# Optimization experiments

Hardware: AMD Instinct MI355X
Metric: run time of the kernel (lower is better)

The kernel has to match this reference:

```python
"""Two-layer interleaved hybrid decoder trunk (causal).

Layer i uses token mixer (i mod 2): even layers run a chunked causal gMLP
spatial-gating unit, odd layers run MoBA block-sparse attention. In every
layer the token mixer runs side by side with 4 cross-attention heads into a
fixed memory of 256 tokens. Both head groups read ONE combined input
projection and their outputs are concatenated and sent through ONE output
projection. Every layer ends with a gated MLP that has a causal depthwise
convolution (width 3) between the up-projection and the activation.

Inputs : x (BATCH, SEQ, D_MODEL) float32, mem (BATCH, 256, D_MODEL) float32,
         plus learned parameters.
Output : (BATCH, SEQ, D_MODEL)
"""
import jax, jax.numpy as jnp
from jax import lax

D_MODEL = 1024
BATCH = 2
SEQ = 16384
DEPTH = 2

HEAD_DIM = 64
N_MEM_TOKENS = 256
N_MEM_HEADS = 4
MEM_WIDTH = N_MEM_HEADS * HEAD_DIM
MIX_WIDTH = D_MODEL
MIXER_WIDTH = MIX_WIDTH - MEM_WIDTH
CHUNK = 128
GMLP_GROUP_DIM = 128
GMLP_GROUPS = MIXER_WIDTH // GMLP_GROUP_DIM
MOBA_HEADS = MIXER_WIDTH // HEAD_DIM
MOBA_BLOCK = 256
MOBA_TOPK = 3
Q_SUB = 64
D_FF = ((8 * D_MODEL // 3 + 127) // 128) * 128
CONV_WIDTH = 3
N_A_LAYERS = (DEPTH + 1) // 2
N_B_LAYERS = DEPTH // 2
EPS = 1e-6
NEG = -1e30


def rms_norm(x, g):
    xf = x.astype(jnp.float32)
    y = xf * lax.rsqrt(jnp.mean(xf * xf, axis=-1, keepdims=True) + EPS)
    return (y * g.astype(jnp.float32)).astype(x.dtype)


def mem_cross_attention(q_m, k_m, v_m, g_q):
    B, S, _ = q_m.shape
    q = rms_norm(q_m.reshape(B, S, N_MEM_HEADS, HEAD_DIM), g_q)
    s = jnp.einsum('bshd,bmhd->bhsm', q, k_m).astype(jnp.float32) * (HEAD_DIM ** -0.5)
    p = jax.nn.softmax(s, axis=-1).astype(v_m.dtype)
    o = jnp.einsum('bhsm,bmhd->bshd', p, v_m)
    return o.reshape(B, S, MEM_WIDTH)


def gmlp_spatial_gating(p_mix, g_sgu, w_s, b_s):
    B, S, _ = p_mix.shape
    z = jax.nn.gelu(p_mix)
    u = z[..., :MIXER_WIDTH]
    v = rms_norm(z[..., MIXER_WIDTH:], g_sgu)
    v = v.reshape(B, S // CHUNK, CHUNK, GMLP_GROUPS, GMLP_GROUP_DIM)
    w_causal = w_s * jnp.tril(jnp.ones((CHUNK, CHUNK), w_s.dtype))
    mixed = jnp.einsum('gts,bcsgd->bctgd', w_causal, v) + b_s.T[:, :, None]
    return u * mixed.reshape(B, S, MIXER_WIDTH)


def moba_attention(q, k, v):
    B, H, S, Dh = q.shape
    nb = -(-S // MOBA_BLOCK)
    pad = nb * MOBA_BLOCK - S
    k_blk = jnp.pad(k, ((0, 0), (0, 0), (0, pad), (0, 0))).reshape(B, H, nb, MOBA_BLOCK, Dh)
    v_blk = jnp.pad(v, ((0, 0), (0, 0), (0, pad), (0, 0))).reshape(B, H, nb, MOBA_BLOCK, Dh)
    k_mean = jnp.mean(k_blk.astype(jnp.float32), axis=3)
    gate = jnp.einsum('bhsd,bhnd->bhsn', q.astype(jnp.float32), k_mean)
    q_block = jnp.arange(S) // MOBA_BLOCK
    past = jnp.arange(nb)[None, :] < q_block[:, None]
    gate = jnp.where(past, gate, NEG)
    n_sel = min(MOBA_TOPK, nb)
    _, sel = lax.top_k(gate, n_sel)

    n_sub = S // Q_SUB
    def to_sub(a):
        return jnp.moveaxis(a.reshape((B, H, n_sub, Q_SUB) + a.shape[3:]), 2, 0)
    q_s = to_sub(q)
    sel_s = to_sub(sel)
    t0 = jnp.arange(n_sub, dtype=jnp.int32) * Q_SUB
    b_idx = jnp.arange(B)[:, None, None]
    h_idx = jnp.arange(H)[None, :, None]
    scale = Dh ** -0.5

    def step(args):
        qb, sb, t = args
        own = t // MOBA_BLOCK
        idx = sb.reshape(B, H, Q_SUB * n_sel)
        k_sel = k_blk[b_idx, h_idx, idx].reshape(B, H, Q_SUB, n_sel, MOBA_BLOCK, Dh)
        v_sel = v_blk[b_idx, h_idx, idx].reshape(B, H, Q_SUB, n_sel, MOBA_BLOCK, Dh)
        k_own = lax.dynamic_index_in_dim(k_blk, own, axis=2, keepdims=False)
        v_own = lax.dynamic_index_in_dim(v_blk, own, axis=2, keepdims=False)
        s_sel = jnp.einsum('bhqd,bhqjkd->bhqjk', qb, k_sel).astype(jnp.float32) * scale
        valid = jnp.arange(n_sel) < own
        s_sel = jnp.where(valid[:, None], s_sel, NEG)
        s_own = jnp.einsum('bhqd,bhkd->bhqk', qb, k_own).astype(jnp.float32) * scale
        q_pos = t + jnp.arange(Q_SUB)
        k_pos = own * MOBA_BLOCK + jnp.arange(MOBA_BLOCK)
        s_own = jnp.where(k_pos[None, :] <= q_pos[:, None], s_own, NEG)
        s_all = jnp.concatenate([s_sel.reshape(B, H, Q_SUB, n_sel * MOBA_BLOCK), s_own], axis=-1)
        p = jax.nn.softmax(s_all, axis=-1).astype(v.dtype)
        p_sel = p[..., :n_sel * MOBA_BLOCK].reshape(B, H, Q_SUB, n_sel, MOBA_BLOCK)
        p_own = p[..., n_sel * MOBA_BLOCK:]
        return (jnp.einsum('bhqjk,bhqjkd->bhqd', p_sel, v_sel)
                + jnp.einsum('bhqk,bhkd->bhqd', p_own, v_own))

    out = lax.map(step, (q_s, sel_s, t0))
    return jnp.moveaxis(out, 0, 2).reshape(B, H, S, Dh)


def conv_gated_ffn(xn, w_up, conv_w, conv_b, w_down):
    h = xn @ w_up
    def shift(a, n):
        return jnp.pad(a[:, :-n], ((0, 0), (n, 0), (0, 0)))
    h = conv_w[2] * h + conv_w[1] * shift(h, 1) + conv_w[0] * shift(h, 2) + conv_b
    gate, val = h[..., :D_FF], h[..., D_FF:]
    return (jax.nn.gelu(gate) * val) @ w_down


def setup_inputs(seed: int = 0) -> dict:
    key = jax.random.key(seed)
    ks = jax.random.split(key, 24)
    f32 = jnp.float32
    def nrm(k, shape, fan_in):
        return jax.random.normal(k, shape, f32) * (fan_in ** -0.5)
    def gain(k, shape):
        return 1.0 + 0.01 * jax.random.normal(k, shape, f32)
    return {
        'x': jax.random.normal(ks[0], (BATCH, SEQ, D_MODEL), f32),
        'mem': jax.random.normal(ks[1], (BATCH, N_MEM_TOKENS, D_MODEL), f32),
        'g_mix': gain(ks[2], (DEPTH, D_MODEL)),
        'g_ffn': gain(ks[3], (DEPTH, D_MODEL)),
        'w_in_a': nrm(ks[4], (N_A_LAYERS, D_MODEL, 2 * MIXER_WIDTH + MEM_WIDTH), D_MODEL),
        'w_out_a': nrm(ks[5], (N_A_LAYERS, MIX_WIDTH, D_MODEL), MIX_WIDTH),
        'g_sgu': gain(ks[6], (N_A_LAYERS, MIXER_WIDTH)),
        'w_s': nrm(ks[7], (N_A_LAYERS, GMLP_GROUPS, CHUNK, CHUNK), CHUNK),
        'b_s': gain(ks[8], (N_A_LAYERS, GMLP_GROUPS, CHUNK)),
        'w_in_b': nrm(ks[9], (N_B_LAYERS, D_MODEL, 3 * MIXER_WIDTH + MEM_WIDTH), D_MODEL),
        'w_out_b': nrm(ks[10], (N_B_LAYERS, MIX_WIDTH, D_MODEL), MIX_WIDTH),
        'g_q_b': gain(ks[11], (N_B_LAYERS, HEAD_DIM)),
        'g_k_b': gain(ks[12], (N_B_LAYERS, HEAD_DIM)),
        'g_mem': gain(ks[13], (D_MODEL,)),
        'w_mem_kv': nrm(ks[14], (D_MODEL, 2 * MEM_WIDTH), D_MODEL),
        'g_km': gain(ks[15], (HEAD_DIM,)),
        'g_qm': gain(ks[16], (DEPTH, HEAD_DIM)),
        'w_up': nrm(ks[17], (DEPTH, D_MODEL, 2 * D_FF), D_MODEL),
        'conv_w': nrm(ks[18], (DEPTH, CONV_WIDTH, 2 * D_FF), CONV_WIDTH),
        'conv_b': 0.01 * jax.random.normal(ks[19], (DEPTH, 2 * D_FF), f32),
        'w_down': nrm(ks[20], (DEPTH, D_FF, D_MODEL), D_FF),
    }


def reference(x, mem, g_mix, g_ffn, w_in_a, w_out_a, g_sgu, w_s, b_s,
              w_in_b, w_out_b, g_q_b, g_k_b, g_mem, w_mem_kv, g_km, g_qm,
              w_up, conv_w, conv_b, w_down):
    B, S, _ = x.shape
    kv = rms_norm(mem, g_mem) @ w_mem_kv
    k_m = rms_norm(kv[..., :MEM_WIDTH].reshape(B, N_MEM_TOKENS, N_MEM_HEADS, HEAD_DIM), g_km)
    v_m = kv[..., MEM_WIDTH:].reshape(B, N_MEM_TOKENS, N_MEM_HEADS, HEAD_DIM)

    h = x
    for i in range(DEPTH):
        xn = rms_norm(h, g_mix[i])
        j = i // 2
        if i % 2 == 0:
            p = xn @ w_in_a[j]
            y_mix = gmlp_spatial_gating(p[..., :2 * MIXER_WIDTH], g_sgu[j], w_s[j], b_s[j])
            y_mem = mem_cross_attention(p[..., 2 * MIXER_WIDTH:], k_m, v_m, g_qm[i])
            w_out = w_out_a[j]
        else:
            p = xn @ w_in_b[j]
            def heads(a, g):
                return rms_norm(a.reshape(B, S, MOBA_HEADS, HEAD_DIM), g).transpose(0, 2, 1, 3)
            q = heads(p[..., :MIXER_WIDTH], g_q_b[j])
            k = heads(p[..., MIXER_WIDTH:2 * MIXER_WIDTH], g_k_b[j])
            v = p[..., 2 * MIXER_WIDTH:3 * MIXER_WIDTH].reshape(B, S, MOBA_HEADS, HEAD_DIM).transpose(0, 2, 1, 3)
            o = moba_attention(q, k, v)
            y_mix = o.transpose(0, 2, 1, 3).reshape(B, S, MIXER_WIDTH)
            y_mem = mem_cross_attention(p[..., 3 * MIXER_WIDTH:], k_m, v_m, g_qm[i])
            w_out = w_out_b[j]
        h = h + jnp.concatenate([y_mix, y_mem], axis=-1) @ w_out
        h = h + conv_gated_ffn(rms_norm(h, g_ffn[i]), w_up[i], conv_w[i], conv_b[i], w_down[i])
    return h
```

## Files before the change

kernel.hip:

```cpp
#include <hip/hip_runtime.h>
#include <cstdio>
#include <cstdint>

#ifndef MK_ONE_LAUNCH
#define MK_ONE_LAUNCH 1
#endif

#define LAS __attribute__((address_space(3)))
#define GAS __attribute__((address_space(1)))
typedef unsigned short f16_t;
typedef _Float16 h16x8 __attribute__((ext_vector_type(8)));
typedef _Float16 h16x4 __attribute__((ext_vector_type(4)));
typedef _Float16 h16x2 __attribute__((ext_vector_type(2)));
typedef float f32x4 __attribute__((ext_vector_type(4)));
typedef float f32x2 __attribute__((ext_vector_type(2)));
typedef unsigned u32x4 __attribute__((ext_vector_type(4)));
typedef unsigned u32x2 __attribute__((ext_vector_type(2)));
typedef GAS unsigned gu32;

constexpr int BATCH = 2, SEQ = 16384, DM = 1024, M = BATCH * SEQ;
constexpr int MIXW = 768, MEMW = 256, NA = 2 * MIXW + MEMW  , NB = 3 * MIXW + MEMW  ;
constexpr int FF = 2816, FF2 = 5632, NMEM = 256, HD = 64;
constexpr int CHUNK = 128, NGRP = 6, MOBA_H = 12, MOBA_BLK = 256, NBLK = SEQ / MOBA_BLK  ;
constexpr float EPS = 1e-6f;
// ... 812 lines not shown
                    acc[dt] = __builtin_amdgcn_mfma_f32_16x16x32_f16(cat8(lo, hi), bf, acc[dt], 0, 0, 0);
                }
            }
            const float bias = bsp[g * CHUNK + t];
#pragma unroll
            for (int pr = 0; pr < 4; ++pr) { const int dt0 = 2 * pr, col = g * 128 + pair16_dim(G, dt0);
                u32x2 xa, xb; xa.x = pkh(acc[dt0][0] + bias, acc[dt0][1] + bias); xa.y = pkh(acc[dt0][2] + bias, acc[dt0][3] + bias);
                xb.x = pkh(acc[dt0 + 1][0] + bias, acc[dt0 + 1][1] + bias); xb.y = pkh(acc[dt0 + 1][2] + bias, acc[dt0 + 1][3] + bias);
                const h16x8 m8 = __builtin_bit_cast(h16x8, pair16(xa, xb));
                *(h16x8*)(Y + (size_t)row * DM + col) = ur[pr] * m8; }
        }
        __syncthreads();
        if (DO_X) xattn_chunk<false>(F, a, chunk, P, NA, 2 * MIXW, a.in[16], Y);
    }
}

__device__ __forceinline__ void moba_load_q(const f16_t* qrow, int G, float maxgk, h16x8& q0, h16x8& q1, float& mb) {
    const h16x8 r0v = *(const h16x8*)(qrow + 8 * G), r1v = *(const h16x8*)(qrow + 32 + 8 * G);
    float q[16], n2 = 0.f;
#pragma unroll
    for (int j = 0; j < 8; ++j) { q[j] = (float)r0v[j]; q[8 + j] = (float)r1v[j]; n2 += q[j] * q[j] + q[8 + j] * q[8 + j]; }
    n2 += __shfl_xor(n2, 16); n2 += __shfl_xor(n2, 32);
    mb = (sqrtf(n2) * maxgk - BOUND_SHIFT) * LOG2E;
    const float c = 0.125f * LOG2E;
    u32x4 w0, w1;
    w0.x = pkh(q[0] * c, q[1] * c); w0.y = pkh(q[2] * c, q[3] * c); w0.z = pkh(q[4] * c, q[5] * c); w0.w = pkh(q[6] * c, q[7] * c);
    w1.x = pkh(q[8] * c, q[9] * c); w1.y = pkh(q[10] * c, q[11] * c); w1.z = pkh(q[12] * c, q[13] * c); w1.w = pkh(q[14] * c, q[15] * c);
    q0 = __builtin_bit_cast(h16x8, w0); q1 = __builtin_bit_cast(h16x8, w1);
}
__device__ __forceinline__ void moba_finish_q(h16x8 r0v, h16x8 r1v, float maxgk, h16x8& q0, h16x8& q1, float& mb) {
    float q[16], n2 = 0.f;
#pragma unroll
    for (int j = 0; j < 8; ++j) { q[j] = (float)r0v[j]; q[8 + j] = (float)r1v[j]; n2 += q[j] * q[j] + q[8 + j] * q[8 + j]; }
    n2 += __shfl_xor(n2, 16); n2 += __shfl_xor(n2, 32);
    mb = (sqrtf(n2) * maxgk - BOUND_SHIFT) * LOG2E;
    const float c = 0.125f * LOG2E;
    u32x4 w0, w1;
    w0.x = pkh(q[0] * c, q[1] * c); w0.y = pkh(q[2] * c, q[3] * c); w0.z = pkh(q[4] * c, q[5] * c); w0.w = pkh(q[6] * c, q[7] * c);
    w1.x = pkh(q[8] * c, q[9] * c); w1.y = pkh(q[10] * c, q[11] * c); w1.z = pkh(q[12] * c, q[13] * c); w1.w = pkh(q[14] * c, q[15] * c);
    q0 = __builtin_bit_cast(h16x8, w0); q1 = __builtin_bit_cast(h16x8, w1);
}
constexpr int LIST_CAP = 768, OFFS_LD = 68;

__device__ __forceinline__ unsigned sel_key(float g, int j) {
    const unsigned b = __builtin_bit_cast(unsigned, g);
    const unsigned o = (b & 0x80000000u) ? ~b : (b | 0x80000000u);
    return (o & ~63u) | (unsigned)(63 - j);
}
#define SEL_INSERT(k) do { const unsigned a_ = min(t0, (k)); t0 = max(t0, (k)); const unsigned b_ = min(t1, a_); t1 = max(t1, a_); t2 = max(t2, b_); } while (0)
__device__ __forceinline__ void moba_select(const Frame& F, const Args& a) {
    const f16_t* P = (const f16_t*)(a.ws + WS_P16);
    const float* kmean = (const float*)(F.ctl + CW_KMEAN);
    unsigned short* LIST = (unsigned short*)(a.ws + WS_LIST); unsigned short* OFFS = (unsigned short*)(a.ws + WS_OFFS);
    LAS unsigned char* KMhi = F.lds; LAS unsigned char* KMlo = F.lds + 8192;
    LAS int* cnt = (LAS int*)(F.lds + 16384);
    LAS int* off = cnt + 64;
    LAS int* cur = off + 72;
    LAS unsigned short* sorted = (LAS unsigned short*)(F.lds + 17408);
    const int lane = F.lane, fr = lane & 15, G = lane >> 4, w = F.wave, tid = F.tid;
    for (int unit = F.vcu; unit < BATCH * NBLK * MOBA_H; unit += F.G) {
        const int h = unit % MOBA_H, qb = (unit / MOBA_H) % NBLK, b = unit / (MOBA_H * NBLK);
        const size_t ub = (size_t)(b * MOBA_H + h) * NBLK + qb;
        __syncthreads();
        if (tid < 64) { cnt[tid] = 0; cur[tid] = 0; }
        { const int j = tid >> 3, c = tid & 7; const float* src = kmean + ((size_t)(b * MOBA_H + h) * NBLK + j) * HD + 8 * c;
          const f32x4 x0 = *(const f32x4*)src, x1 = *(const f32x4*)(src + 4);
          const float v[8] = {x0[0], x0[1], x0[2], x0[3], x1[0], x1[1], x1[2], x1[3]}; float hi[8], lo[8];
#pragma unroll
          for (int e = 0; e < 8; ++e) { hi[e] = (float)(_Float16)v[e]; lo[e] = v[e] - hi[e]; }
          u32x4 wh, wl; wh.x = pkh(hi[0], hi[1]); wh.y = pkh(hi[2], hi[3]); wh.z = pkh(hi[4], hi[5]); wh.w = pkh(hi[6], hi[7]);
          wl.x = pkh(lo[0], lo[1]); wl.y = pkh(lo[2], lo[3]); wl.z = pkh(lo[4], lo[5]); wl.w = pkh(lo[6], lo[7]);
          *(LAS u32x4*)(KMhi + j * 128 + ((c ^ (j & 7)) << 4)) = wh; *(LAS u32x4*)(KMlo + j * 128 + ((c ^ (j & 7)) << 4)) = wl; }
        __syncthreads();
        const int nsel = qb < 3 ? qb : 3, njt = qb > 0 ? ((qb - 1) >> 4) + 1 : 0;
        int isel[2] = {0, 0};
#pragma unroll
        for (int rep = 0; rep < 2; ++rep) {
            const int qi = 16 * (w + 8 * rep) + fr;
            const f16_t* qp = P + (size_t)(b * SEQ + qb * MOBA_BLK + qi) * NB + h * HD + 8 * G;
            const h16x8 q0 = *(const h16x8*)qp, q1 = *(const h16x8*)(qp + 32);
            unsigned t0 = 0u, t1 = 0u, t2 = 0u;
            const int kof0 = fr * 128 + (((0 + G) ^ (fr & 7)) << 4), kof1 = fr * 128 + (((4 + G) ^ (fr & 7)) << 4);
            for (int jt = 0; jt < njt; ++jt) {
                f32x4 acc = {0.f, 0.f, 0.f, 0.f};
                acc = __builtin_amdgcn_mfma_f32_16x16x32_f16(*(LAS const h16x8*)(KMhi + jt * 2048 + kof0), q0, acc, 0, 0, 0);
                acc = __builtin_amdgcn_mfma_f32_16x16x32_f16(*(LAS const h16x8*)(KMhi + jt * 2048 + kof1), q1, acc, 0, 0, 0);
                acc = __builtin_amdgcn_mfma_f32_16x16x32_f16(*(LAS const h16x8*)(KMlo + jt * 2048 + kof0), q0, acc, 0, 0, 0);
                acc = __builtin_amdgcn_mfma_f32_16x16x32_f16(*(LAS const h16x8*)(KMlo + jt * 2048 + kof1), q1, acc, 0, 0, 0);
#pragma unroll
                for (int e = 0; e < 4; ++e) { const int j = 16 * jt + 4 * G + e; const unsigned k = (j < qb) ? sel_key(acc[e], j) : 0u; SEL_INSERT(k); }
            }
#pragma unroll
            for (int x = 16; x <= 32; x <<= 1) {
                const unsigned p0 = (unsigned)__shfl_xor((int)t0, x), p1 = (unsigned)__shfl_xor((int)t1, x), p2 = (unsigned)__shfl_xor((int)t2, x);
                SEL_INSERT(p0); SEL_INSERT(p1); SEL_INSERT(p2);
            }
            const unsigned tk = (G == 0) ? t0 : (G == 1) ? t1 : t2;
            isel[rep] = 63 - (int)(tk & 63u);
            if (G < nsel) __hip_atomic_fetch_add(cnt + isel[rep], 1, __ATOMIC_RELAXED, __HIP_MEMORY_SCOPE_WORKGROUP);
        }
        __syncthreads();
        if (w == 0) { const int c = cnt[lane]; int s = c;
#pragma unroll
            for (int o = 1; o < 64; o <<= 1) { const int t = __shfl_up(s, o); if (lane >= o) s += t; }
            off[lane] = s - c; if (lane == 63) off[64] = s; }
        __syncthreads();
#pragma unroll
        for (int rep = 0; rep < 2; ++rep) if (G < nsel) {
            const int qi = 16 * (w + 8 * rep) + fr;
            const int pos = __hip_atomic_fetch_add(cur + isel[rep], 1, __ATOMIC_RELAXED, __HIP_MEMORY_SCOPE_WORKGROUP);
            sorted[off[isel[rep]] + pos] = (unsigned short)((qi << 2) | G); }
        __syncthreads();
        const int total = off[64];
        for (int k = tid; k < total; k += 512) LIST[ub * LIST_CAP + k] = sorted[k];
        if (tid < 65) OFFS[ub * OFFS_LD + tid] = (unsigned short)off[tid];
    }
}
#undef SEL_INSERT

constexpr int SP_PART = 512;
struct SpItem { int n, lq, j; unsigned short raw; };
__device__ __forceinline__ void sp_prefetch(int it, int bh, LAS const int* IP, LAS const int* NJ, LAS const unsigned short* cum, LAS const unsigned short* offs, const unsigned short* LIST,
                                            const f16_t* P, LAS unsigned char* img, int wave, int lane, int tid, SpItem& o) {
    int l2 = 0, h2 = 64; while (h2 - l2 > 1) { const int mid = (l2 + h2) >> 1; if (IP[mid] <= it) l2 = mid; else h2 = mid; }
    const int j = l2, part = it - IP[l2], b = bh / MOBA_H, h = bh % MOBA_H;
    int n = NJ[j] - part * SP_PART; if (n > SP_PART) n = SP_PART; o.n = n; o.j = j;
    const f16_t* kb = P + (size_t)(b * SEQ + j * MOBA_BLK) * NB + MIXW + h * HD;
    dma_kv_imgs(img, img + 32768, kb, kb + MIXW, wave, lane);
    const int ei = (lane < 32) ? 32 * wave + lane : 256 + 32 * wave + (lane - 32);
    if (ei < n) { const int e = part * SP_PART + ei; const LAS unsigned short* cj = cum + j; int lq = 0, hq = 64;
        while (hq - lq > 1) { const int mid = (lq + hq) >> 1; if ((int)cj[mid * NBLK] <= e) lq = mid; else hq = mid; }
        o.lq = lq;
        o.raw = LIST[((size_t)bh * NBLK + lq) * LIST_CAP + offs[lq * OFFS_LD + j] + (e - (int)cj[lq * NBLK])]; }
}
template <bool ENGINE, int ESTEPS>
__device__ __forceinline__ void moba_sparse(const Frame& F, const Args& a, int rep) {
    const f16_t* P = (const f16_t*)(a.ws + WS_P16);
    const unsigned short* LIST = (const unsigned short*)(a.ws + WS_LIST); const unsigned short* OFFS = (const unsigned short*)(a.ws + WS_OFFS);
    f16_t* PO = (f16_t*)(a.ws + WS_PO); float* PL = (float*)(a.ws + WS_PL);
    const int ncl = F.G / 8; if (ncl == 0) return;
    const int xg = F.vcu / ncl; if (xg >= 8) return;
    LAS unsigned short* offs = (LAS unsigned short*)(F.lds + 131072);
    LAS unsigned short* cum = (LAS unsigned short*)(F.lds + 139776);
    LAS int* NJ = (LAS int*)(F.lds + 147968);
    LAS int* IP = NJ + 64;
    LAS unsigned* plist = (LAS unsigned*)(F.lds + 148992);
    LAS int* itq = (LAS int*)(F.lds + 151040);
    const int lane = F.lane, fr = lane & 15, G = lane >> 4, w = F.wave, tid = F.tid;
    const float maxgk = wave_max(fabsf(a.in[12][lane]));
    for (int bl = 0; bl < 3; ++bl) {
        const int bh = xg + 8 * bl, b = bh / MOBA_H, h = bh % MOBA_H;
        unsigned* qctr = (unsigned*)(F.ctl + CW_QUEUE + 64 * (xg * 3 + bl) + 2048 * rep);
        __syncthreads();
        for (int i = tid; i < NBLK * OFFS_LD / 2; i += 512) ((LAS unsigned*)offs)[i] = ((const unsigned*)(OFFS + (size_t)bh * NBLK * OFFS_LD))[i];
        if (tid == 0) { itq[0] = (int)__hip_atomic_fetch_add(qctr, 1u, RLX_AGENT); itq[1] = (int)__hip_atomic_fetch_add(qctr, 1u, RLX_AGENT); }
        __syncthreads();
        if (tid < 64) { const int j = tid; int acc = 0;
            for (int qb = 0; qb < NBLK; ++qb) { cum[qb * NBLK + j] = (unsigned short)acc;
                if (qb > j && j < NBLK - 1) acc += (int)offs[qb * OFFS_LD + j + 1] - (int)offs[qb * OFFS_LD + j]; }
            NJ[j] = acc;
            const int c = (acc + SP_PART - 1) / SP_PART; int s = c;
#pragma unroll
            for (int o = 1; o < 64; o <<= 1) { const int t = __shfl_up(s, o); if (lane >= o) s += t; }
            IP[j] = s - c; if (j == 63) IP[64] = s; }
        __syncthreads();
        const int TI = IP[64];
        int it_cur = itq[0], it_nxt = itq[1], cb = 0;
        SpItem pf; pf.n = 0; pf.lq = 0; pf.j = 0; pf.raw = 0;
        if (it_cur < TI) sp_prefetch(it_cur, bh, IP, NJ, cum, offs, LIST, P, F.lds, w, lane, tid, pf);
        const int ei = (lane < 32) ? 32 * w + lane : 256 + 32 * w + (lane - 32);
        bool qready = false;
        int n = 0; unsigned ment = 0u, ea = 0u, eb = 0u; h16x8 ra0, ra1, rb0, rb1;
        for (int iter = 0;; ++iter) {
            const int coming = (iter == 0) ? it_cur : it_nxt; const bool have = coming < TI;
            if (!qready) {
                VM_WAIT();
                n = have ? pf.n : 0;
                ment = 0u; if (ei < n) ment = ((unsigned)(pf.lq * MOBA_BLK + (int)(pf.raw >> 2)) << 2) | (unsigned)(pf.raw & 3);
                const int nq = n - 32 * w;
                if (nq > 0) { ea = (unsigned)__shfl((int)ment, fr < nq ? fr : nq - 1); eb = (unsigned)__shfl((int)ment, 16 + fr < nq ? 16 + fr : nq - 1);
                    const f16_t* pa = P + (size_t)(b * SEQ + (int)(ea >> 2)) * NB + h * HD + 8 * G; const f16_t* pb = P + (size_t)(b * SEQ + (int)(eb >> 2)) * NB + h * HD + 8 * G;
                    ra0 = *(const h16x8*)pa; ra1 = *(const h16x8*)(pa + 32); rb0 = *(const h16x8*)pb; rb1 = *(const h16x8*)(pb + 32); }
            }
            const int nw0 = n - 32 * w, nw1 = n - 256 - 32 * w;
            __syncthreads();
            if (iter > 0) { it_cur = it_nxt; it_nxt = itq[0]; }
            if (it_cur >= TI) break;
            LAS const unsigned char* Kimg = F.lds + cb * 65536; LAS const unsigned char* Vimg = Kimg + 32768;
            unsigned nn = 0u; if (tid == 0) nn = __hip_atomic_fetch_add(qctr, 1u, RLX_AGENT);
            const int npairs = nw0 <= 0 ? 0 : (nw1 > 0 ? 2 : 1);
            const bool more = it_nxt < TI;
            if (more) sp_prefetch(it_nxt, bh, IP, NJ, cum, offs, LIST, P, F.lds + (cb ^ 1) * 65536, w, lane, tid, pf);
            qready = false;
            for (int k = 0; k < npairs; ++k) {
                const int nwk = k ? nw1 : nw0;
                const bool va = fr < nwk, vb = 16 + fr < nwk; const unsigned cea = ea, ceb = eb;
                const int ta = (int)(cea >> 2), tb = (int)(ceb >> 2);
                h16x8 qa0, qa1, qb0, qb1; float mba, mbb;
                moba_finish_q(ra0, ra1, maxgk, qa0, qa1, mba); moba_finish_q(rb0, rb1, maxgk, qb0, qb1, mbb);
                if (k + 1 < npairs) {
                    ea = (unsigned)__shfl((int)ment, 32 + (fr < nw1 ? fr : nw1 - 1)); eb = (unsigned)__shfl((int)ment, 32 + (16 + fr < nw1 ? 16 + fr : nw1 - 1));
                    const f16_t* pa = P + (size_t)(b * SEQ + (int)(ea >> 2)) * NB + h * HD + 8 * G; const f16_t* pb = P + (size_t)(b * SEQ + (int)(eb >> 2)) * NB + h * HD + 8 * G;
                    ra0 = *(const h16x8*)pa; ra1 = *(const h16x8*)(pa + 32); rb0 = *(const h16x8*)pb; rb1 = *(const h16x8*)(pb + 32); }
                else if (k == 1 && more) {
                    n = pf.n;
                    ment = 0u; if (ei < n) ment = ((unsigned)(pf.lq * MOBA_BLK + (int)(pf.raw >> 2)) << 2) | (unsigned)(pf.raw & 3);
                    const int nq = n - 32 * w;
                    if (nq > 0) { ea = (unsigned)__shfl((int)ment, fr < nq ? fr : nq - 1); eb = (unsigned)__shfl((int)ment, 16 + fr < nq ? 16 + fr : nq - 1);
                        const f16_t* pa = P + (size_t)(b * SEQ + (int)(ea >> 2)) * NB + h * HD + 8 * G; const f16_t* pb = P + (size_t)(b * SEQ + (int)(eb >> 2)) * NB + h * HD + 8 * G;
                        ra0 = *(const h16x8*)pa; ra1 = *(const h16x8*)(pa + 32); rb0 = *(const h16x8*)pb; rb1 = *(const h16x8*)(pb + 32); }
                    qready = true; }
                f32x4 oa[4], ob[4]; float lsa = 0.f, lsb = 0.f;
#pragma unroll
                for (int dt = 0; dt < 4; ++dt) { oa[dt] = (f32x4){0.f, 0.f, 0.f, 0.f}; ob[dt] = oa[dt]; }
                if (ENGINE || ESTEPS > 0) attn_tile2<false, true>(Kimg, Vimg, Kimg, Vimg, ENGINE ? MOBA_BLK / 32 : ESTEPS, qa0, qa1, mba, 0, qb0, qb1, mbb, 0, oa, ob, lsa, lsb, lane); else { lsa = mba; lsb = mbb; oa[0][0] = (float)qa0[0] + (float)qa1[1]; ob[0][0] = (float)qb0[0] + (float)qb1[1]; }
                const float ila = 1.0f / lsa, ilb = 1.0f / lsb;
                if (!ENGINE) { asm volatile("" :: "v"(lsa), "v"(lsb), "v"(oa[0][0]), "v"(ob[0][0])); }
                { const size_t pia = ((size_t)bh * SEQ + ta) * 3 + (cea & 3u), pib = ((size_t)bh * SEQ + tb) * 3 + (ceb & 3u);
                  u32x4 sa[2], sb[2];
#pragma unroll
                  for (int pr = 0; pr < 2; ++pr) { const int dt0 = 2 * pr; u32x2 x, y;
                      x.x = pkh(oa[dt0][0] * ila, oa[dt0][1] * ila); x.y = pkh(oa[dt0][2] * ila, oa[dt0][3] * ila); y.x = pkh(oa[dt0 + 1][0] * ila, oa[dt0 + 1][1] * ila); y.y = pkh(oa[dt0 + 1][2] * ila, oa[dt0 + 1][3] * ila); sa[pr] = pair16(x, y);
                      x.x = pkh(ob[dt0][0] * ilb, ob[dt0][1] * ilb); x.y = pkh(ob[dt0][2] * ilb, ob[dt0][3] * ilb); y.x = pkh(ob[dt0 + 1][0] * ilb, ob[dt0 + 1][1] * ilb); y.y = pkh(ob[dt0 + 1][2] * ilb, ob[dt0 + 1][3] * ilb); sb[pr] = pair16(x, y); }
                  if (va && ENGINE) { *(u32x4*)(PO + pia * HD + pair16_dim(G, 0)) = sa[0]; *(u32x4*)(PO + pia * HD + pair16_dim(G, 2)) = sa[1]; if (G == 0) PL[pia] = lsa; }
                  if (vb && ENGINE) { *(u32x4*)(PO + pib * HD + pair16_dim(G, 0)) = sb[0]; *(u32x4*)(PO + pib * HD + pair16_dim(G, 2)) = sb[1]; if (G == 0) PL[pib] = lsb; } }
            }
            if (tid == 0) itq[0] = (int)nn;
            cb ^= 1;
        }
    }
}

template <bool PR_ENG, bool PR_PART, bool PR_ST>
__device__ __forceinline__ void moba_own(const Frame& F, const Args& a) {
    const f16_t* P = (const f16_t*)(a.ws + WS_P16); f16_t* Y = (f16_t*)(a.ws + WS_Y16);
    const f16_t* PO = (const f16_t*)(a.ws + WS_PO); const float* PL = (const float*)(a.ws + WS_PL);
    const int lane = F.lane, fr = lane & 15, G = lane >> 4, w = F.wave;
    const float maxgk = wave_max(fabsf(a.in[12][lane]));
    for (int up = F.vcu; up < BATCH * MOBA_H * NBLK / 2; up += F.G) {
        const int bh = up / (NBLK / 2), b = bh / MOBA_H, h = bh % MOBA_H, qb0 = 2 * (up % (NBLK / 2));
        __syncthreads();
#pragma unroll
        for (int k = 0; k < 2; ++k) { const f16_t* kb = P + (size_t)(b * SEQ + (qb0 + k) * MOBA_BLK) * NB + MIXW + h * HD;
            dma_kv_imgs(F.lds + k * 65536, F.lds + k * 65536 + 32768, kb, kb + MIXW, w, lane); }
        const int dt0 = w, dt1 = 7 - w;
        const int tq[2][2] = {{qb0 * MOBA_BLK + 32 * dt0 + fr, qb0 * MOBA_BLK + 32 * dt0 + 16 + fr}, {(qb0 + 1) * MOBA_BLK + 32 * dt1 + fr, (qb0 + 1) * MOBA_BLK + 32 * dt1 + 16 + fr}};
        VM_WAIT();
        __syncthreads();
#pragma unroll
        for (int k = 0; k < 2; ++k) {
            const int qb = qb0 + k, nsel = qb < 3 ? qb : 3, dti = k ? dt1 : dt0;
            const int ta = tq[k][0], tb = tq[k][1];
            h16x8 q0[2][2], q1[2][2]; float mb[2][2];
#pragma unroll
            for (int t = 0; t < 2; ++t) moba_load_q(P + (size_t)(b * SEQ + tq[k][t]) * NB + h * HD, G, maxgk, q0[k][t], q1[k][t], mb[k][t]);
            f32x4 oa[4], ob[4]; float lsa = 0.f, lsb = 0.f;
#pragma unroll
            for (int dt = 0; dt < 4; ++dt) { oa[dt] = (f32x4){0.f, 0.f, 0.f, 0.f}; ob[dt] = oa[dt]; }
            LAS const unsigned char* Ki = F.lds + k * 65536;
            if (PR_ENG) attn_tile2<true, true>(Ki, Ki + 32768, Ki, Ki + 32768, dti + 1, q0[k][0], q1[k][0], mb[k][0], 32 * dti + fr, q0[k][1], q1[k][1], mb[k][1], 32 * dti + 16 + fr, oa, ob, lsa, lsb, lane); else { lsa = mb[k][0] + (float)q0[k][0][0] + (float)q1[k][0][1]; lsb = mb[k][1] + (float)q0[k][1][0] + (float)q1[k][1][1]; }
            float pl[2][3]; u32x4 pw[2][3][2];
#pragma unroll
            for (int slot = 0; slot < 3; ++slot) if (PR_PART && slot < nsel) {
                const size_t pia = ((size_t)bh * SEQ + ta) * 3 + slot, pib = ((size_t)bh * SEQ + tb) * 3 + slot;
                pl[0][slot] = __builtin_nontemporal_load(PL + pia); pl[1][slot] = __builtin_nontemporal_load(PL + pib);
#pragma unroll
                for (int pr = 0; pr < 2; ++pr) { pw[0][slot][pr] = __builtin_nontemporal_load((const u32x4*)(PO + pia * HD + pair16_dim(G, 2 * pr))); pw[1][slot][pr] = __builtin_nontemporal_load((const u32x4*)(PO + pib * HD + pair16_dim(G, 2 * pr))); } }
#pragma unroll
            for (int slot = 0; slot < 3; ++slot) if (PR_PART && slot < nsel) {
#pragma unroll
                for (int pr = 0; pr < 2; ++pr) { u32x2 xa, ya, xb, yb; unpair16(pw[0][slot][pr], xa, ya); unpair16(pw[1][slot][pr], xb, yb);
                    const h16x4 va0 = __builtin_bit_cast(h16x4, xa), va1 = __builtin_bit_cast(h16x4, ya), vb0 = __builtin_bit_cast(h16x4, xb), vb1 = __builtin_bit_cast(h16x4, yb);
#pragma unroll
                    for (int e = 0; e < 4; ++e) { oa[2 * pr][e] += pl[0][slot] * (float)va0[e]; oa[2 * pr + 1][e] += pl[0][slot] * (float)va1[e]; ob[2 * pr][e] += pl[1][slot] * (float)vb0[e]; ob[2 * pr + 1][e] += pl[1][slot] * (float)vb1[e]; } }
                lsa += pl[0][slot]; lsb += pl[1][slot]; }
            const float ila = 1.0f / lsa, ilb = 1.0f / lsb;
            if (PR_ST) { store_o8((unsigned char*)Y + (size_t)(b * SEQ + ta) * DM + h * HD, oa, ila, G); store_o8((unsigned char*)Y + (size_t)(b * SEQ + tb) * DM + h * HD, ob, ilb, G); }
            else asm volatile("" :: "v"(oa[0][0] * ila), "v"(ob[0][0] * ilb));
        }
    }
}
__device__ __forceinline__ void xattn_b(const Frame& F, const Args& a) {
    const f16_t* P = (const f16_t*)(a.ws + WS_P16); f16_t* Y = (f16_t*)(a.ws + WS_Y16);
    __syncthreads();
    for (int chunk = F.vcu; chunk < M / CHUNK; chunk += F.G) xattn_chunk<true>(F, a, chunk, P, NB, 3 * MIXW, a.in[16] + HD, Y);
}

__device__ __forceinline__ void ffn_fixup(const Frame& F, const float* bnd_g, const float* cw, const float* cb, f16_t* U) {
    constexpr int HALF = pg8::HALF, NNU = FF2 / 256, TOTAL = (M / 256) * NNU * HALF, NIT = 3;
    const int stride = F.G * (NWAVES * 64);
    for (int base = F.vcu * (NWAVES * 64) + F.tid; base < TOTAL; base += NIT * stride) {
    float x[NIT][2][4], wv[NIT][2][4];
#pragma unroll
    for (int k = 0; k < NIT; ++k) {
        const int idx = base + k * stride, id2 = idx < TOTAL ? idx : 0;
        const int j = id2 & (HALF - 1), unit = id2 >> 7, pm = unit / NNU, pn = unit % NNU;
        const float* own = bnd_g + (size_t)unit * 1024; const bool first = (pm % (SEQ / 256)) == 0; const float* prv = first ? own : own - (size_t)NNU * 1024;
#pragma unroll
        for (int part = 0; part < 2; ++part) {
            const int c = part * HALF + j, gc = part * FF + pn * HALF + j;
            const float a2 = prv[2 * 256 + c], a1 = prv[3 * 256 + c];
            x[k][part][0] = first ? 0.f : a2; x[k][part][1] = first ? 0.f : a1; x[k][part][2] = own[c]; x[k][part][3] = own[256 + c];
            wv[k][part][0] = cw[gc]; wv[k][part][1] = cw[FF2 + gc]; wv[k][part][2] = cw[2 * FF2 + gc]; wv[k][part][3] = cb[gc];
        }
    }
#pragma unroll
    for (int k = 0; k < NIT; ++k) {
        const int idx = base + k * stride; if (idx >= TOTAL) break;
        const int j = idx & (HALF - 1), unit = idx >> 7, pm = unit / NNU, pn = unit % NNU;
        float h0[2], h1[2];
#pragma unroll
        for (int part = 0; part < 2; ++part) {
            h0[part] = fmaf(wv[k][part][0], x[k][part][0], fmaf(wv[k][part][1], x[k][part][1], fmaf(wv[k][part][2], x[k][part][2], wv[k][part][3])));
            h1[part] = fmaf(wv[k][part][0], x[k][part][1], fmaf(wv[k][part][1], x[k][part][2], fmaf(wv[k][part][2], x[k][part][3], wv[k][part][3])));
        }
        f16_t* up = U + (size_t)(pm * 256) * FF + pn * HALF + j;
        up[0] = f2h(gelu_tanh(h0[0]) * h0[1]); up[FF] = f2h(gelu_tanh(h1[0]) * h1[1]);
    }
    }
}

__global__ void __launch_bounds__(NWAVES * 64, 2) fwd_kernel(Args args) {
    extern __shared__ __attribute__((aligned(16))) unsigned char lds_raw[];
    Frame F;
    F.lds = (LAS unsigned char*)lds_raw;
    F.MISC = (volatile LAS unsigned*)(F.lds + MISC_OFF);
    F.tid = threadIdx.x; F.lane = F.tid & 63; F.wave = __builtin_amdgcn_readfirstlane(F.tid >> 6);
    F.G = gridDim.x; { const int bx = blockIdx.x; F.vcu = (F.G % 8 == 0) ? (bx % 8) * (F.G / 8) + bx / 8 : bx; }
    unsigned char* ws = args.ws;
    F.ctl = (gu32*)(ws + WS_CTL);
    for (int u = F.tid; u < 64; u += NWAVES * 64) ((LAS unsigned*)(F.lds + MISC_OFF))[u] = 0u;
    __syncthreads();
    const int lo = args.ph_lo, hi = args.ph_hi;
    XcdBarrier bar; bar.bar = (unsigned*)(F.ctl + CW_BAR); bar.x = 0; bar.st = nullptr;
    if (hi - lo > 1) bar = xcd_barrier_post((unsigned*)(F.ctl + CW_BAR), F.MISC + 8);
#define IN(k) (lo <= (k) && (k) < hi)
#ifndef PROBE_BARX
#define PROBE_BARX 0
#endif
#define SEAM(k) do { if (IN(k) && IN((k) + 1)) { xcd_barrier(bar); if (PROBE_BARX && (k) == 2) { for (int r_ = 0; r_ < 10; ++r_) xcd_barrier(bar); } } } while (0)
    LAS unsigned char* ring = F.lds; LAS unsigned char* xl = F.lds + XCH_OFF;
    f16_t* A16 = (f16_t*)(ws + WS_A16); f16_t* Y16 = (f16_t*)(ws + WS_Y16); f16_t* P16 = (f16_t*)(ws + WS_P16);
    float* SS0 = (float*)(F.ctl + CW_SS0); float* SSV = (float*)(F.ctl + CW_SSV); float* SS1 = (float*)(F.ctl + CW_SS1); float* SS2 = (float*)(F.ctl + CW_SS2); float* SS3 = (float*)(F.ctl + CW_SS3);
    float* KMEAN = (float*)(F.ctl + CW_KMEAN);
    const int c = (int)blockIdx.x;

#ifndef PROBE_DUP
#define PROBE_DUP -1
#endif
#define RUNS(k) for (int rep = 0; rep < (((k) == PROBE_DUP) ? 2 : 1); ++rep)
    if (IN(0)) { RUNS(0) p0_prologue(F, args); } SEAM(0);
    if (IN(1)) { { pg8::Gemm g{(const f16_t*)(ws + WS_MEM16), (const f16_t*)(ws + WS_WKV), DM}; pg8::Order S; S.init(2, 2, F.G, (c + 4) % F.G, 0);
        pg8::EpiKV E{(f16_t*)(ws + WS_KM16), (f16_t*)(ws + WS_VM16), (const float*)(F.ctl + CW_SSM), args.in[15]}; pg8::gemm_phase<pg8::EpiKV, true>(ring, xl, g, S, E); }
      RUNS(1) { pg8::Gemm g{A16, (const f16_t*)(ws + WS_WINA), DM}; pg8::Order S; S.init(M / 256, NA / 256, F.G, c, 0);
        pg8::EpiInA E{P16, SS0, SSV, rep > 0}; pg8::gemm_phase<pg8::EpiInA, true>(ring, xl, g, S, E); }
      { int ilo = ((M / 256) * (NA / 256)) % F.G, ihi = F.G - 4; if (ihi - ilo < 8) { ilo = 0; ihi = F.G; }
        if (c >= ilo && c < ihi) { __syncthreads(); p0_late_weights(F, args, (c - ilo) * NWAVES + F.wave, (ihi - ilo) * NWAVES); __syncthreads(); } } } SEAM(1);
#ifndef PROBE_P2
#define PROBE_P2 0
#endif
    if (IN(2)) { mixer_a<true, true>(F, args); if (PROBE_P2 == 1) mixer_a<true, false>(F, args); if (PROBE_P2 == 2) mixer_a<false, true>(F, args); } SEAM(2);
    if (IN(3)) { RUNS(3) { pg8::Gemm g{Y16, (const f16_t*)(ws + WS_WOUTA), DM}; pg8::Order S; S.init(M / 256, DM / 256, F.G, c, 0);
        pg8::EpiRes E{A16, nullptr, SS1, rep > 0, nullptr, 1.0f}; pg8::gemm_phase<pg8::EpiRes, true>(ring, xl, g, S, E); } } SEAM(3);
    float* BNDG = (float*)(ws + WS_Y16);
    if (IN(4)) { RUNS(4) { pg8::Gemm g{A16, (const f16_t*)(ws + WS_WUP0), DM}; pg8::Order S; S.init(M / 256, FF2 / 256, F.G, c, 0);
        pg8::EpiUp E{P16, SS1, args.in[18], args.in[19], BNDG}; pg8::gemm_phase<pg8::EpiUp, true>(ring, xl, g, S, E); }
      if (hi - lo > 1) xcd_barrier(bar);
      ffn_fixup(F, BNDG, args.in[18], args.in[19], P16);
#ifdef PROBE_NULL4
      { pg8::Gemm g{A16, (const f16_t*)(ws + WS_WUP0), DM}; pg8::Order S; S.init(M / 256, FF2 / 256, F.G, c, 0); pg8::EpiNull E{}; pg8::gemm_phase<pg8::EpiNull, true>(ring, xl, g, S, E); }
#endif
    } SEAM(4);
    if (IN(5)) { RUNS(5) { pg8::Gemm g{P16, (const f16_t*)(ws + WS_WDN0), FF}; pg8::Order S; S.init(M / 256, DM / 256, F.G, c, 0);
        pg8::EpiRes E{A16, nullptr, SS2, rep > 0, ws + WS_PO  , 1.0f}; pg8::gemm_phase<pg8::EpiRes, true>(ring, xl, g, S, E); } } SEAM(5);
    if (IN(6)) { RUNS(6) { pg8::Gemm g{(const f16_t*)(ws + WS_PO), (const f16_t*)(ws + WS_WINB), DM / 2};   pg8::Order S; S.init(M / 256, NB / 256, F.G, c, 0);
        pg8::EpiInB E{P16, SS2, args.in[11], args.in[12], KMEAN, rep > 0, 1.0f / (F8_SA * F8_SW)}; pg8::gemm_phase<pg8::EpiInB, true, true>(ring, xl, g, S, E); } } SEAM(6);
#ifndef PROBE_P7
#define PROBE_P7 0
#endif
// ... 47 lines not shown
```

Baseline: 1.793 ms.

## Parallelize MoBA offset prefix sums and move next-item prefetch after first tile

```diff
diff --git a/kernel.hip b/kernel.hip
--- a/kernel.hip
+++ b/kernel.hip
@@ -988,13 +988,22 @@
         const int bh = xg + 8 * bl, b = bh / MOBA_H, h = bh % MOBA_H;
         unsigned* qctr = (unsigned*)(F.ctl + CW_QUEUE + 64 * (xg * 3 + bl) + 2048 * rep);
         __syncthreads();
-        for (int i = tid; i < NBLK * OFFS_LD / 2; i += 512) ((LAS unsigned*)offs)[i] = ((const unsigned*)(OFFS + (size_t)bh * NBLK * OFFS_LD))[i];
+        { constexpr int NW = NBLK * OFFS_LD / 2, NL = (NW + 511) / 512; unsigned tv[NL]; const unsigned* src = (const unsigned*)(OFFS + (size_t)bh * NBLK * OFFS_LD);
+#pragma unroll
+          for (int i = 0; i < NL; ++i) { const int ix = tid + 512 * i; tv[i] = src[ix < NW ? ix : 0]; }
+#pragma unroll
+          for (int i = 0; i < NL; ++i) { const int ix = tid + 512 * i; if (ix < NW) ((LAS unsigned*)offs)[ix] = tv[i]; } }
         if (tid == 0) { itq[0] = (int)__hip_atomic_fetch_add(qctr, 1u, RLX_AGENT); itq[1] = (int)__hip_atomic_fetch_add(qctr, 1u, RLX_AGENT); }
         __syncthreads();
-        if (tid < 64) { const int j = tid; int acc = 0;
-            for (int qb = 0; qb < NBLK; ++qb) { cum[qb * NBLK + j] = (unsigned short)acc;
-                if (qb > j && j < NBLK - 1) acc += (int)offs[qb * OFFS_LD + j + 1] - (int)offs[qb * OFFS_LD + j]; }
-            NJ[j] = acc;
+#pragma unroll
+        for (int jj = 0; jj < 8; ++jj) { const int j = 8 * w + jj, qb = lane;
+            const int c = (qb > j && j < NBLK - 1) ? (int)offs[qb * OFFS_LD + j + 1] - (int)offs[qb * OFFS_LD + j] : 0; int sc = c;
+#pragma unroll
+            for (int o = 1; o < 64; o <<= 1) { const int t = __shfl_up(sc, o); if (lane >= o) sc += t; }
+            cum[qb * NBLK + j] = (unsigned short)(sc - c);
+            if (lane == 63) NJ[j] = sc; }
+        __syncthreads();
+        if (tid < 64) { const int j = tid; const int acc = NJ[j];
             const int c = (acc + SP_PART - 1) / SP_PART; int s = c;
 #pragma unroll
             for (int o = 1; o < 64; o <<= 1) { const int t = __shfl_up(s, o); if (lane >= o) s += t; }
@@ -1004,30 +1013,23 @@
         int it_cur = itq[0], it_nxt = itq[1], cb = 0;
         SpItem pf; pf.n = 0; pf.lq = 0; pf.j = 0; pf.raw = 0;
         if (it_cur < TI) sp_prefetch(it_cur, bh, IP, NJ, cum, offs, LIST, P, F.lds, w, lane, tid, pf);
-        const int ei = (lane < 32) ? 32 * w + lane : 256 + 32 * w + (lane - 32);
-        bool qready = false;
-        int n = 0; unsigned ment = 0u, ea = 0u, eb = 0u; h16x8 ra0, ra1, rb0, rb1;
         for (int iter = 0;; ++iter) {
+            VM_WAIT();
             const int coming = (iter == 0) ? it_cur : it_nxt; const bool have = coming < TI;
-            if (!qready) {
-                VM_WAIT();
-                n = have ? pf.n : 0;
-                ment = 0u; if (ei < n) ment = ((unsigned)(pf.lq * MOBA_BLK + (int)(pf.raw >> 2)) << 2) | (unsigned)(pf.raw & 3);
-                const int nq = n - 32 * w;
-                if (nq > 0) { ea = (unsigned)__shfl((int)ment, fr < nq ? fr : nq - 1); eb = (unsigned)__shfl((int)ment, 16 + fr < nq ? 16 + fr : nq - 1);
-                    const f16_t* pa = P + (size_t)(b * SEQ + (int)(ea >> 2)) * NB + h * HD + 8 * G; const f16_t* pb = P + (size_t)(b * SEQ + (int)(eb >> 2)) * NB + h * HD + 8 * G;
-                    ra0 = *(const h16x8*)pa; ra1 = *(const h16x8*)(pa + 32); rb0 = *(const h16x8*)pb; rb1 = *(const h16x8*)(pb + 32); }
-            }
+            const int n = have ? pf.n : 0;
+            const int ei = (lane < 32) ? 32 * w + lane : 256 + 32 * w + (lane - 32);
+            unsigned ment = 0u; if (ei < n) ment = ((unsigned)(pf.lq * MOBA_BLK + (int)(pf.raw >> 2)) << 2) | (unsigned)(pf.raw & 3);
             const int nw0 = n - 32 * w, nw1 = n - 256 - 32 * w;
+            unsigned ea = 0u, eb = 0u; h16x8 ra0, ra1, rb0, rb1;
+            if (nw0 > 0) { ea = (unsigned)__shfl((int)ment, fr < nw0 ? fr : nw0 - 1); eb = (unsigned)__shfl((int)ment, 16 + fr < nw0 ? 16 + fr : nw0 - 1);
+                const f16_t* pa = P + (size_t)(b * SEQ + (int)(ea >> 2)) * NB + h * HD + 8 * G; const f16_t* pb = P + (size_t)(b * SEQ + (int)(eb >> 2)) * NB + h * HD + 8 * G;
+                ra0 = *(const h16x8*)pa; ra1 = *(const h16x8*)(pa + 32); rb0 = *(const h16x8*)pb; rb1 = *(const h16x8*)(pb + 32); }
             __syncthreads();
             if (iter > 0) { it_cur = it_nxt; it_nxt = itq[0]; }
             if (it_cur >= TI) break;
             LAS const unsigned char* Kimg = F.lds + cb * 65536; LAS const unsigned char* Vimg = Kimg + 32768;
             unsigned nn = 0u; if (tid == 0) nn = __hip_atomic_fetch_add(qctr, 1u, RLX_AGENT);
-            const int npairs = nw0 <= 0 ? 0 : (nw1 > 0 ? 2 : 1);
-            const bool more = it_nxt < TI;
-            if (more) sp_prefetch(it_nxt, bh, IP, NJ, cum, offs, LIST, P, F.lds + (cb ^ 1) * 65536, w, lane, tid, pf);
-            qready = false;
+            const int npairs = nw0 <= 0 ? 0 : (nw1 > 0 ? 2 : 1); bool done_pf = false;
             for (int k = 0; k < npairs; ++k) {
                 const int nwk = k ? nw1 : nw0;
                 const bool va = fr < nwk, vb = 16 + fr < nwk; const unsigned cea = ea, ceb = eb;
@@ -1038,14 +1040,7 @@
                     ea = (unsigned)__shfl((int)ment, 32 + (fr < nw1 ? fr : nw1 - 1)); eb = (unsigned)__shfl((int)ment, 32 + (16 + fr < nw1 ? 16 + fr : nw1 - 1));
                     const f16_t* pa = P + (size_t)(b * SEQ + (int)(ea >> 2)) * NB + h * HD + 8 * G; const f16_t* pb = P + (size_t)(b * SEQ + (int)(eb >> 2)) * NB + h * HD + 8 * G;
                     ra0 = *(const h16x8*)pa; ra1 = *(const h16x8*)(pa + 32); rb0 = *(const h16x8*)pb; rb1 = *(const h16x8*)(pb + 32); }
-                else if (k == 1 && more) {
-                    n = pf.n;
-                    ment = 0u; if (ei < n) ment = ((unsigned)(pf.lq * MOBA_BLK + (int)(pf.raw >> 2)) << 2) | (unsigned)(pf.raw & 3);
-                    const int nq = n - 32 * w;
-                    if (nq > 0) { ea = (unsigned)__shfl((int)ment, fr < nq ? fr : nq - 1); eb = (unsigned)__shfl((int)ment, 16 + fr < nq ? 16 + fr : nq - 1);
-                        const f16_t* pa = P + (size_t)(b * SEQ + (int)(ea >> 2)) * NB + h * HD + 8 * G; const f16_t* pb = P + (size_t)(b * SEQ + (int)(eb >> 2)) * NB + h * HD + 8 * G;
-                        ra0 = *(const h16x8*)pa; ra1 = *(const h16x8*)(pa + 32); rb0 = *(const h16x8*)pb; rb1 = *(const h16x8*)(pb + 32); }
-                    qready = true; }
+                else { done_pf = true; if (it_nxt < TI) sp_prefetch(it_nxt, bh, IP, NJ, cum, offs, LIST, P, F.lds + (cb ^ 1) * 65536, w, lane, tid, pf); }
                 f32x4 oa[4], ob[4]; float lsa = 0.f, lsb = 0.f;
 #pragma unroll
                 for (int dt = 0; dt < 4; ++dt) { oa[dt] = (f32x4){0.f, 0.f, 0.f, 0.f}; ob[dt] = oa[dt]; }
@@ -1061,6 +1056,7 @@
                   if (va && ENGINE) { *(u32x4*)(PO + pia * HD + pair16_dim(G, 0)) = sa[0]; *(u32x4*)(PO + pia * HD + pair16_dim(G, 2)) = sa[1]; if (G == 0) PL[pia] = lsa; }
                   if (vb && ENGINE) { *(u32x4*)(PO + pib * HD + pair16_dim(G, 0)) = sb[0]; *(u32x4*)(PO + pib * HD + pair16_dim(G, 2)) = sb[1]; if (G == 0) PL[pib] = lsb; } }
             }
+            if (!done_pf && it_nxt < TI) sp_prefetch(it_nxt, bh, IP, NJ, cum, offs, LIST, P, F.lds + (cb ^ 1) * 65536, w, lane, tid, pf);
             if (tid == 0) itq[0] = (int)nn;
             cb ^= 1;
         }
```

After: 1.780 ms. About the same (-0.7%).
